# Performance work log

Hardware: AMD Instinct MI355X
Metric: run time of the kernel (lower is better)

Reference implementation:

```python
"""One layer of a hybrid causal decoder trunk with parallel gated token mixers.

Layer (pre-RMSNorm everywhere, residual stream x of shape (B, S, D_MODEL)):
  x = x + 1/2 * SwiGLU_1(RMSNorm(x))                        # macaron half-step FFN (before mixing)
  h = RMSNorm(x)
  [c_q | k_a | v_a | k_idx | w_idx | q_b | k_b | v_b | g_a | g_b] = h @ W_in   # single combined projection
  y_a = DSA sparse attention (lightning indexer -> top-k key gather, MQA keys/values,
        low-rank queries, QK-norm, rotary)                 # (B, S, 512)
  y_b = stick-breaking attention (no softmax, no positions, strictly causal)  # (B, S, 512)
  x = x + W_out( sigmoid(g_a) * (y_a @ W_oA) + sigmoid(g_b) * (y_b @ W_oB) )
  x = x + 1/2 * SwiGLU_2(RMSNorm(x))                        # macaron half-step FFN (after mixing)
Inputs: x (BATCH, SEQ, D_MODEL) float32, positions (BATCH, SEQ) int32, per-layer weights with a
leading DEPTH axis. Output: (BATCH, SEQ, D_MODEL).
"""
import jax, jax.numpy as jnp
from jax import lax
import numpy as np

D_MODEL = 1024
BATCH = 8
SEQ = 4096
DEPTH = 1

HEAD_DIM = 64
A_HEADS = 8
A_Q_RANK = 256
A_V_LATENT = 128
IDX_HEADS = 8
IDX_DIM = 64
B_HEADS = 8
D_FF = 2816
MAX_TOPK = 256
Q_BLOCK = 128
ROPE_THETA = 10000.0
EPS = 1e-6
A_WIDTH = A_HEADS * HEAD_DIM
B_WIDTH = B_HEADS * HEAD_DIM
IN_SPLITS = (A_Q_RANK, HEAD_DIM, A_V_LATENT, IDX_DIM, IDX_HEADS,
             B_WIDTH, B_WIDTH, B_WIDTH, D_MODEL, D_MODEL)
IN_COLS = sum(IN_SPLITS)


def rms_norm(x, g):
    xf = x.astype(jnp.float32)
    y = xf * lax.rsqrt(jnp.mean(xf * xf, axis=-1, keepdims=True) + EPS)
    return (y * g.astype(jnp.float32)).astype(x.dtype)


def swiglu(h, w_gate, w_up, w_down):
    return (jax.nn.silu(h @ w_gate) * (h @ w_up)) @ w_down


def rope_tables(positions, dim):
    inv_freq = ROPE_THETA ** (-jnp.arange(0, dim, 2, dtype=jnp.float32) / dim)
    ang = positions.astype(jnp.float32)[..., None] * inv_freq
    return jnp.cos(ang), jnp.sin(ang)


def apply_rope(x, cos, sin):
    xf = x.astype(jnp.float32)
    x1, x2 = jnp.split(xf, 2, axis=-1)
    return jnp.concatenate([x1 * cos - x2 * sin, x1 * sin + x2 * cos], axis=-1).astype(x.dtype)


def dsa_attention(q_a, k_a, v_a, q_idx, k_idx, w_idx, w_uv, top_k):
    bsz, seq = k_a.shape[0], k_a.shape[1]
    n_blocks = seq // Q_BLOCK
    key_pos = jnp.arange(seq)

    def block(i):
        q0 = i * Q_BLOCK
        qa = lax.dynamic_slice_in_dim(q_a, q0, Q_BLOCK, axis=1)
        qi = lax.dynamic_slice_in_dim(q_idx, q0, Q_BLOCK, axis=1)
        wi = lax.dynamic_slice_in_dim(w_idx, q0, Q_BLOCK, axis=1)
        t_pos = q0 + jnp.arange(Q_BLOCK)
        dots = jnp.einsum('bthd,bsd->bths', qi.astype(jnp.float32), k_idx.astype(jnp.float32))
        score = jnp.einsum('bths,bth->bts', jax.nn.relu(dots), wi.astype(jnp.float32))
        causal = key_pos[None, :] <= t_pos[:, None]
        score = jnp.where(causal[None], score, -jnp.inf)
        _, idx = lax.top_k(score, top_k)
        valid = idx <= t_pos[None, :, None]
        flat = idx.reshape(bsz, Q_BLOCK * top_k)[:, :, None]
        kg = jnp.take_along_axis(k_a, flat, axis=1).reshape(bsz, Q_BLOCK, top_k, HEAD_DIM)
        vg = jnp.take_along_axis(v_a, flat, axis=1).reshape(bsz, Q_BLOCK, top_k, A_V_LATENT)
        logits = jnp.einsum('bthd,btkd->bthk', qa.astype(jnp.float32), kg.astype(jnp.float32)) * (HEAD_DIM ** -0.5)
        logits = jnp.where(valid[:, :, None, :], logits, -jnp.inf)
        p = jax.nn.softmax(logits, axis=-1).astype(v_a.dtype)
        o_lat = jnp.einsum('bthk,btkc->bthc', p, vg)
        o = jnp.einsum('bthc,hcd->bthd', o_lat, w_uv)
        return o.reshape(bsz, Q_BLOCK, A_WIDTH)

    out = lax.map(block, jnp.arange(n_blocks))
    return out.transpose(1, 0, 2, 3).reshape(bsz, seq, A_WIDTH)


def stick_breaking_attention(q_b, k_b, v_b):
    bsz, seq = q_b.shape[0], q_b.shape[1]
    n_blocks = seq // Q_BLOCK
    key_pos = jnp.arange(seq)

    def block(i):
        q0 = i * Q_BLOCK
        qb = lax.dynamic_slice_in_dim(q_b, q0, Q_BLOCK, axis=1)
        t_pos = q0 + jnp.arange(Q_BLOCK)
        z = jnp.einsum('bthd,bshd->bhts', qb.astype(jnp.float32), k_b.astype(jnp.float32)) * (HEAD_DIM ** -0.5)
        strict = (key_pos[None, :] < t_pos[:, None])[None, None]
        log_not = jnp.where(strict, jax.nn.log_sigmoid(-z), 0.0)
        between = lax.cumsum(log_not, axis=3, reverse=True) - log_not
        log_a = jax.nn.log_sigmoid(z) + between
        a = jnp.where(strict, jnp.exp(log_a), 0.0).astype(v_b.dtype)
        o = jnp.einsum('bhts,bshd->bthd', a, v_b)
        return o.reshape(bsz, Q_BLOCK, B_WIDTH)

    out = lax.map(block, jnp.arange(n_blocks))
    return out.transpose(1, 0, 2, 3).reshape(bsz, seq, B_WIDTH)


def setup_inputs(seed: int = 0) -> dict:
    key = jax.random.key(seed)
    ks = jax.random.split(key, 24)
    f32 = jnp.float32

    def w(k, shape, fan_in):
        return jax.random.normal(k, shape, f32) * (fan_in ** -0.5)

    def gain(k, shape):
        return 1.0 + 0.02 * jax.random.normal(k, shape, f32)

    L = DEPTH
    return {
        'x': jax.random.normal(ks[0], (BATCH, SEQ, D_MODEL), f32),
        'positions': jnp.broadcast_to(jnp.arange(SEQ, dtype=jnp.int32), (BATCH, SEQ)),
        'g_ffn1': gain(ks[1], (L, D_MODEL)),
        'w1_gate': w(ks[2], (L, D_MODEL, D_FF), D_MODEL),
        'w1_up': w(ks[3], (L, D_MODEL, D_FF), D_MODEL),
        'w1_down': w(ks[4], (L, D_FF, D_MODEL), D_FF),
        'g_mix': gain(ks[5], (L, D_MODEL)),
        'w_in': w(ks[6], (L, D_MODEL, IN_COLS), D_MODEL),
        'g_cq': gain(ks[7], (L, A_Q_RANK)),
        'w_uq_a': w(ks[8], (L, A_Q_RANK, A_WIDTH), A_Q_RANK),
        'w_q_idx': w(ks[9], (L, A_Q_RANK, IDX_HEADS * IDX_DIM), A_Q_RANK),
        'g_q_a': gain(ks[10], (L, HEAD_DIM)),
        'g_k_a': gain(ks[11], (L, HEAD_DIM)),
        'w_uv_a': w(ks[12], (L, A_HEADS, A_V_LATENT, HEAD_DIM), A_V_LATENT),
        'w_o_a': w(ks[13], (L, A_WIDTH, D_MODEL), A_WIDTH),
        'w_o_b': w(ks[14], (L, B_WIDTH, D_MODEL), B_WIDTH),
        'w_out': w(ks[15], (L, D_MODEL, D_MODEL), D_MODEL),
        'g_ffn2': gain(ks[16], (L, D_MODEL)),
        'w2_gate': w(ks[17], (L, D_MODEL, D_FF), D_MODEL),
        'w2_up': w(ks[18], (L, D_MODEL, D_FF), D_MODEL),
        'w2_down': w(ks[19], (L, D_FF, D_MODEL), D_FF),
    }


def reference(x, positions, g_ffn1, w1_gate, w1_up, w1_down, g_mix, w_in, g_cq, w_uq_a, w_q_idx,
              g_q_a, g_k_a, w_uv_a, w_o_a, w_o_b, w_out, g_ffn2, w2_gate, w2_up, w2_down):
    bsz, seq, _ = x.shape
    top_k = min(MAX_TOPK, seq // 4)
    cos, sin = rope_tables(positions, HEAD_DIM)
    cos_h, sin_h = cos[:, :, None, :], sin[:, :, None, :]
    offsets = [int(o) for o in np.cumsum(IN_SPLITS)[:-1]]
    for l in range(DEPTH):
        x = x + 0.5 * swiglu(rms_norm(x, g_ffn1[l]), w1_gate[l], w1_up[l], w1_down[l])

        h = rms_norm(x, g_mix[l])
        proj = h @ w_in[l]
        (c_q, k_a, v_a, k_idx, w_idx, q_b, k_b, v_b, gate_a, gate_b) = jnp.split(proj, offsets, axis=-1)

        c_q = rms_norm(c_q, g_cq[l])
        q_a = (c_q @ w_uq_a[l]).reshape(bsz, seq, A_HEADS, HEAD_DIM)
        q_a = apply_rope(rms_norm(q_a, g_q_a[l]), cos_h, sin_h)
        k_a = apply_rope(rms_norm(k_a, g_k_a[l]), cos, sin)
        q_idx = apply_rope((c_q @ w_q_idx[l]).reshape(bsz, seq, IDX_HEADS, IDX_DIM), cos_h, sin_h)
        k_idx = apply_rope(k_idx, cos, sin)
        w_idx = w_idx * ((IDX_HEADS ** -0.5) * (IDX_DIM ** -0.5))
        y_a = dsa_attention(q_a, k_a, v_a, q_idx, k_idx, w_idx, w_uv_a[l], top_k)

        y_b = stick_breaking_attention(q_b.reshape(bsz, seq, B_HEADS, HEAD_DIM),
                                       k_b.reshape(bsz, seq, B_HEADS, HEAD_DIM),
                                       v_b.reshape(bsz, seq, B_HEADS, HEAD_DIM))

        merged = jax.nn.sigmoid(gate_a) * (y_a @ w_o_a[l]) + jax.nn.sigmoid(gate_b) * (y_b @ w_o_b[l])
        x = x + merged @ w_out[l]

        x = x + 0.5 * swiglu(rms_norm(x, g_ffn2[l]), w2_gate[l], w2_up[l], w2_down[l])
    return x
```

## Files before the change

### kernel.hip

```cpp
#include <hip/hip_runtime.h>
#include <hip/hip_cooperative_groups.h>
#include <stdint.h>
#include <stdio.h>
namespace cg = cooperative_groups;

#ifndef MULTI_LAUNCH
#define MULTI_LAUNCH 0
#endif

#define DI __device__ __forceinline__
typedef unsigned short bf16_t;
typedef __attribute__((ext_vector_type(8))) short bf16x8;
typedef __attribute__((ext_vector_type(16))) float f32x16;
typedef __attribute__((ext_vector_type(4))) float f32x4;
typedef __attribute__((ext_vector_type(4))) unsigned u32x4;
typedef __attribute__((ext_vector_type(2))) unsigned u32x2;

constexpr int T_ = 32768, S_ = 4096, D_ = 1024, FF = 2816;
constexpr int PA_LD = 1536;
constexpr int PA_KA = 256, PA_VA = 320, PA_KI = 448, PA_QB = 512, PA_KB = 1024;
constexpr float EPS = 1e-6f;
constexpr float LOG2E = 1.4426950408889634f;

constexpr size_t W1GU = 0;
constexpr size_t W1D = W1GU + (size_t)5632 * 1024;
constexpr size_t W2GU = W1D + (size_t)1024 * 2816;
constexpr size_t W2D = W2GU + (size_t)5632 * 1024;
constexpr size_t WIN = W2D + (size_t)1024 * 2816;
constexpr size_t WQ = WIN + (size_t)4096 * 1024;
constexpr size_t WUV = WQ + (size_t)1024 * 256;
constexpr size_t WOA = WUV + (size_t)512 * 128;
constexpr size_t WOB = WOA + (size_t)1024 * 512;
constexpr size_t WOUT = WOB + (size_t)1024 * 512;
constexpr size_t WB_ELEMS = WOUT + (size_t)1024 * 1024;
constexpr size_t OFF_WB = 0;
constexpr size_t OFF_H = (WB_ELEMS * 2 + 255) & ~(size_t)255;
constexpr size_t OFF_PA = OFF_H + (size_t)T_ * 1024 * 2;
constexpr size_t OFF_VT = OFF_PA + (size_t)T_ * PA_LD * 2;
constexpr size_t OFF_GATES = OFF_VT + (size_t)T_ * 512 * 2;
constexpr size_t OFF_SLAB = OFF_GATES + (size_t)T_ * 2048 * 2;
constexpr size_t OFF_WIDX = OFF_SLAB + (size_t)512 * 16 * 4096 * 4;
constexpr size_t OFF_ROPE = OFF_WIDX + (size_t)T_ * 8 * 4;
constexpr size_t OFF_CNT = OFF_ROPE + (size_t)T_ * 32 * 8;
constexpr size_t WS_NEED = OFF_CNT + 256 + 16384;
static_assert(WS_NEED <= (size_t)512 * 1024 * 1024, "workspace too large");
static_assert((size_t)T_ * FF * 2 <= OFF_SLAB - OFF_PA, "U must fit in PA+VT+GATES");

constexpr int SMEM_BYTES = 131072 + 2048;
__shared__ int g_sched[4];
constexpr int NTHR = 512, NWAVE = 8;

struct Params {
  const float* x; const int* pos;
  const float *g_ffn1, *w1g, *w1u, *w1d, *g_mix, *w_in, *g_cq, *w_uq, *w_qi, *g_qa, *g_ka, *w_uv, *w_oa, *w_ob, *w_out, *g_ffn2, *w2g, *w2u, *w2d;
  float* out;
  char* ws;
};

typedef __attribute__((ext_vector_type(2))) __bf16 bf16x2_t;
typedef __attribute__((ext_vector_type(2))) float f32x2_t;
DI unsigned pack2(float a, float b) { f32x2_t v = {a, b}; return __builtin_bit_cast(unsigned, __builtin_convertvector(v, bf16x2_t)); }
DI unsigned f2bf(float x) { return pack2(x, 0.f) & 0xffffu; }
DI float bf2f(unsigned v) { return __uint_as_float(v << 16); }
DI float bflo(unsigned v) { return __uint_as_float(v << 16); }
DI float bfhi(unsigned v) { return __uint_as_float(v & 0xffff0000u); }
DI float fexp2(float x) { return __builtin_amdgcn_exp2f(x); }
DI float frcp(float x) { return __builtin_amdgcn_rcpf(x); }
DI float wave_sum(float v) {
#pragma unroll
  for (int o = 32; o > 0; o >>= 1) v += __shfl_xor(v, o);
  return v;
}
#define MFMA32(a, b, c) __builtin_amdgcn_mfma_f32_32x32x16_bf16((a), (b), (c), 0, 0, 0)
#define MFMA16(a, b, c) __builtin_amdgcn_mfma_f32_16x16x32_bf16((a), (b), (c), 0, 0, 0)
DI bf16x8 ld_frag_g(const bf16_t* p) { return __builtin_bit_cast(bf16x8, *(const u32x4*)p); }
DI bf16x8 ld_frag_s(const char* p) { return __builtin_bit_cast(bf16x8, *(const u32x4*)p); }
DI int otid() { int t = threadIdx.x; asm volatile("" : "+v"(t)); return t; }
DI int owid(int tid) { return __builtin_amdgcn_readfirstlane(tid >> 6); }
DI int crow(int reg, int g) { return (reg & 3) + 8 * (reg >> 2) + 4 * g; }

DI const float* prep_col(const Params& p, int mat, int r, int& ld) {
  switch (mat) {
    case 0: case 2: {
      int j = r >> 8, q = r & 255; int half = q >> 7, c = q & 127;
      int n = j * 128 + c; ld = FF;
      const float* g = mat == 0 ? p.w1g : p.w2g; const float* u = mat == 0 ? p.w1u : p.w2u;
      return (half ? u : g) + n;
    }
    case 1: ld = D_; return p.w1d + r;
    case 3: ld = D_; return p.w2d + r;
    case 4: {
      ld = 4104;
      if (r < 512) return p.w_in + r;
      return p.w_in + r + 8;
    }
    case 5: {
      ld = 512;
      int T = r >> 8, q = r & 255; int hl = (q & 127) >> 5, d = (q >> 7) * 32 + (q & 31);
      int col = ((T & 1) * 4 + hl) * 64 + d;
      return (T < 2 ? p.w_uq : p.w_qi) + col;
    }
    case 6: { ld = 64; int h = r >> 6, d = r & 63; return p.w_uv + h * 8192 + d; }
    case 7: ld = D_; return p.w_oa + r;
    case 8: ld = D_; return p.w_ob + r;
    default: ld = D_; return p.w_out + r;
  }
}

DI void prep_transpose_tile(const Params& p, bool valid, int mat, int K, bf16_t* dst, int tile, float* lds, int t) {
  const int nkt = K >> 6;
  const int r0 = (tile / nkt) * 32, k0 = (tile % nkt) * 64;
  const int tx = t & 31, ty = t >> 5;
  if (valid) {
    int ld; const float* col = prep_col(p, mat, r0 + tx, ld);
#pragma unroll
    for (int i = 0; i < 8; ++i) {
      int k = k0 + ty + 8 * i;
      float v = 0.f;
      if (col) { v = col[(size_t)k * ld]; if (mat == 5) v *= p.g_cq[k]; }
      lds[tx * 65 + ty + 8 * i] = v;
    }
  }
  __syncthreads();
  if (valid) {
    const int row = t >> 3, kc = (t & 7) * 8;
    const float* s = lds + row * 65 + kc;
    u32x4 o; o[0] = pack2(s[0], s[1]); o[1] = pack2(s[2], s[3]); o[2] = pack2(s[4], s[5]); o[3] = pack2(s[6], s[7]);
    *(u32x4*)(dst + (size_t)(r0 + row) * K + k0 + kc) = o;
  }
  __syncthreads();
}

DI void rmsnorm_row(const float* __restrict__ xr, const float* __restrict__ g, bf16_t* __restrict__ o) {
  const int lane = otid() & 63;
  float4 v[4]; float ss = 0.f;
#pragma unroll
  for (int j = 0; j < 4; ++j) { v[j] = *(const float4*)(xr + lane * 4 + 256 * j); ss += v[j].x * v[j].x + v[j].y * v[j].y + v[j].z * v[j].z + v[j].w * v[j].w; }
  ss = wave_sum(ss);
  const float rs = rsqrtf(ss * (1.f / 1024.f) + EPS);
#pragma unroll
  for (int j = 0; j < 4; ++j) {
    float4 gg = *(const float4*)(g + lane * 4 + 256 * j);
    u32x2 w; w[0] = pack2(v[j].x * rs * gg.x, v[j].y * rs * gg.y); w[1] = pack2(v[j].z * rs * gg.z, v[j].w * rs * gg.w);
    *(u32x2*)(o + lane * 4 + 256 * j) = w;
  }
}

DI void phase_rmsnorm(const float* __restrict__ src, const float* __restrict__ g, bf16_t* __restrict__ dst) {
  const int wid = owid(otid());
  for (int it = blockIdx.x; it < T_ / NWAVE; it += gridDim.x) {
    int row = it * NWAVE + wid;
    rmsnorm_row(src + (size_t)row * D_, g, dst + (size_t)row * D_);
  }
}

DI void phase_rmsnorm_widx(const Params& p, char* smem) {
  const int tid = otid(), lane = tid & 63, wid = owid(tid);
  float* wl = (float*)smem;
  for (int e = tid; e < 8 * 1024; e += NTHR) { int k = e >> 3, h = e & 7; wl[h * 1024 + k] = p.w_in[(size_t)k * 4104 + 512 + h]; }
  __syncthreads();
  const float* src = p.out; const float* g = p.g_mix;
  bf16_t* dst = (bf16_t*)(p.ws + OFF_H);
  float* WI = (float*)(p.ws + OFF_WIDX);
  for (int it = blockIdx.x; it < T_ / NWAVE; it += gridDim.x) {
    const int row = it * NWAVE + wid;
    const float* xr = src + (size_t)row * D_;
    float4 v[4]; float ss = 0.f;
#pragma unroll
    for (int j = 0; j < 4; ++j) { v[j] = *(const float4*)(xr + lane * 4 + 256 * j); ss += v[j].x * v[j].x + v[j].y * v[j].y + v[j].z * v[j].z + v[j].w * v[j].w; }
    ss = wave_sum(ss);
    const float rs = rsqrtf(ss * (1.f / 1024.f) + EPS);
    float acc[8];
#pragma unroll
    for (int h = 0; h < 8; ++h) acc[h] = 0.f;
#pragma unroll
    for (int j = 0; j < 4; ++j) {
      float4 gg = *(const float4*)(g + lane * 4 + 256 * j);
      const float y0 = v[j].x * rs * gg.x, y1 = v[j].y * rs * gg.y, y2 = v[j].z * rs * gg.z, y3 = v[j].w * rs * gg.w;
      u32x2 w; w[0] = pack2(y0, y1); w[1] = pack2(y2, y3);
      *(u32x2*)(dst + (size_t)row * D_ + lane * 4 + 256 * j) = w;
#pragma unroll
      for (int h = 0; h < 8; ++h) {
        const f32x4 ww = *(const f32x4*)(wl + h * 1024 + lane * 4 + 256 * j);
        acc[h] += y0 * ww[0] + y1 * ww[1] + y2 * ww[2] + y3 * ww[3];
      }
    }
#pragma unroll
    for (int h = 0; h < 8; ++h) acc[h] = wave_sum(acc[h]);
    if (lane < 8) {
      float r = acc[0];
#pragma unroll
      for (int h = 1; h < 8; ++h) r = lane == h ? acc[h] : r;
      WI[(size_t)row * 8 + lane] = r * 0.04419417382415922f;
    }
  }
  __syncthreads();
}

DI void phase_prep(const Params& p, char* smem) {
  bf16_t* wb = (bf16_t*)(p.ws + OFF_WB);
  const int tid = otid(), vb = tid >> 8, t = tid & 255;
  float* lds = (float*)smem + vb * 2112;
  constexpr int c0 = 2816, c1 = c0 + 1408, c2 = c1 + 2816, c3 = c2 + 1408, c4 = c3 + 2048, c5 = c4 + 128, c6 = c5 + 32, c7 = c6 + 256, c8 = c7 + 256, c9 = c8 + 512;
  static_assert((c9 & 1) == 0, "pairs");
  for (int it0 = blockIdx.x; it0 < c9 / 2; it0 += gridDim.x) {
    const int it = it0 * 2 + vb;
    int mat, K, base; size_t off;
    if (it < c0) { mat = 0; K = 1024; base = 0; off = W1GU; }
    else if (it < c1) { mat = 1; K = 2816; base = c0; off = W1D; }
    else if (it < c2) { mat = 2; K = 1024; base = c1; off = W2GU; }
    else if (it < c3) { mat = 3; K = 2816; base = c2; off = W2D; }
    else if (it < c4) { mat = 4; K = 1024; base = c3; off = WIN; }
    else if (it < c5) { mat = 5; K = 256; base = c4; off = WQ; }
    else if (it < c6) { mat = 6; K = 128; base = c5; off = WUV; }
    else if (it < c7) { mat = 7; K = 512; base = c6; off = WOA; }
    else if (it < c8) { mat = 8; K = 512; base = c7; off = WOB; }
    else { mat = 9; K = 1024; base = c8; off = WOUT; }
    prep_transpose_tile(p, true, mat, K, wb + off, it - base, lds, t);
  }
  {
    const int wid = owid(tid);
    for (int it = blockIdx.x; it < T_ / NWAVE; it += gridDim.x) {
      int row = it * NWAVE + wid;
      rmsnorm_row(p.x + (size_t)row * D_, p.g_ffn1, (bf16_t*)(p.ws + OFF_H) + (size_t)row * D_);
    }
  }
  for (int it = blockIdx.x; it < T_ * 32 / NTHR; it += gridDim.x) {
    int e = it * NTHR + tid;
    int tok = e >> 5, i = e & 31;
    float inv_freq = exp2f(-(float)i * (13.287712379549449f / 32.f));
    float ang = (float)p.pos[tok] * inv_freq;
    double rev = (double)ang * 0.15915494309189535;
    rev -= floor(rev);
    float r = (float)rev;
    float2 cs; cs.x = __builtin_amdgcn_cosf(r); cs.y = __builtin_amdgcn_sinf(r);
    ((float2*)(p.ws + OFF_ROPE))[e] = cs;
  }
}

typedef f32x4 acc8p_t[2][2][4][2];
constexpr int G_BK = 64, G_HALF = 128, G_HT = G_HALF * G_BK;
DI int lds_byte(int r, int c) {
  int st = (r >> 4) * 2 + (c >> 5), rr = r & 15, cc = c & 31, ob = rr * 64 + cc * 2;
  return st * 1024 + (ob ^ (((ob >> 9) & 1) << 5));
}
DI void stage_rc(int b, int& R, int& C) {
  int st = b / 1024, sb = b % 1024, swz = sb ^ (((sb >> 9) & 1) << 5);
  R = (st >> 1) * 16 + swz / 64; C = (st & 1) * 32 + (swz % 64) / 2;
}
template <int LDA, int LDB, int NKT>
DI void gemm8p(const bf16_t* __restrict__ A, const bf16_t* __restrict__ Bt, char* smem, acc8p_t& acc) {
  static_assert(NKT >= 4 && (NKT % 2) == 0, "K tiles");
  bf16_t* shm = (bf16_t*)smem;
  const int tid = otid();
  const int wid = owid(tid), lane = tid & 63, wr = wid >> 2, wc = wid & 3, fr = lane & 15, fq = lane >> 4;
#define SA(b, h) (shm + ((b) * 2 + (h)) * G_HT)
#define SB(b, h) (shm + (4 + (b) * 2 + (h)) * G_HT)
  unsigned sofa[2], sofb[2];
#pragma unroll
  for (int _i = 0; _i < 2; ++_i) { int _r, _c; stage_rc(tid * 16 + _i * 8192, _r, _c); sofa[_i] = (unsigned)(_r * LDA + _c); sofb[_i] = (unsigned)(_r * LDB + _c); }
#define STAGE(P, BASE, LD, br, kt, SOF) do { const bf16_t* _ub = (BASE) + ((long)(br) * (LD) + (long)(kt) * G_BK);     \
    _Pragma("unroll") for (int _i = 0; _i < 2; ++_i) { \
      __builtin_amdgcn_global_load_lds((const unsigned*)(_ub + SOF[_i]), \
        (unsigned*)((char*)(P) + tid * 16 + _i * 8192), 16, 0, 0); } } while (0)
#define LDA_(dst, b, h) _Pragma("unroll") for (int m = 0; m < 4; ++m) _Pragma("unroll") for (int k = 0; k < 2; ++k) \
    dst[m][k] = *reinterpret_cast<const bf16x8*>((char*)SA(b, h) + lds_byte(wr * 64 + m * 16 + fr, k * 32 + fq * 8))
#define LDB_(dst, b, h) _Pragma("unroll") for (int n = 0; n < 2; ++n) _Pragma("unroll") for (int k = 0; k < 2; ++k) \
    dst[n][k] = *reinterpret_cast<const bf16x8*>((char*)SB(b, h) + lds_byte(wc * 32 + n * 16 + fr, k * 32 + fq * 8))
#define MMA(ai, bj, At_, Bt_) do { __builtin_amdgcn_s_setprio(1); \
    _Pragma("unroll") for (int m = 0; m < 4; ++m) _Pragma("unroll") for (int n = 0; n < 2; ++n) _Pragma("unroll") for (int k = 0; k < 2; ++k) \
      acc[ai][bj][m][n] = __builtin_amdgcn_mfma_f32_16x16x32_bf16(At_[m][k], Bt_[n][k], acc[ai][bj][m][n], 0, 0, 0); \
    __builtin_amdgcn_s_setprio(0); } while (0)
#define WAIT_V(n) asm volatile("s_waitcnt vmcnt(" #n ")" ::: "memory")
#define WAIT_L(n) asm volatile("s_waitcnt lgkmcnt(" #n ")" ::: "memory")
#define BAR __builtin_amdgcn_s_barrier()
#define SCHED __builtin_amdgcn_sched_barrier(0)
#pragma unroll
  for (int a = 0; a < 2; ++a)
#pragma unroll
    for (int b = 0; b < 2; ++b)
#pragma unroll
      for (int m = 0; m < 4; ++m)
#pragma unroll
        for (int n = 0; n < 2; ++n) acc[a][b][m][n] = f32x4{0.f, 0.f, 0.f, 0.f};
  bf16x8 At[4][2], B0[2][2], B1[2][2];
  constexpr int nt = NKT;
  WAIT_V(0);
  SCHED;
  STAGE(SB(0, 0), Bt, LDB, 0, 0, sofb); STAGE(SA(0, 0), A, LDA, 0, 0, sofa);
  STAGE(SB(0, 1), Bt, LDB, G_HALF, 0, sofb); STAGE(SA(0, 1), A, LDA, G_HALF, 0, sofa);
  if (wr == 1) BAR;
  WAIT_V(4); BAR;
  STAGE(SB(1, 0), Bt, LDB, 0, 1, sofb); STAGE(SA(1, 0), A, LDA, 0, 1, sofa); STAGE(SB(1, 1), Bt, LDB, G_HALF, 1, sofb);
  WAIT_V(6); BAR;
  for (int t = 0; t < nt - 2; t += 2) {
    LDB_(B0, 0, 0); SCHED; LDA_(At, 0, 0); STAGE(SA(1, 1), A, LDA, G_HALF, t + 1, sofa);
    WAIT_L(8); BAR; WAIT_L(0); MMA(0, 0, At, B0); BAR; SCHED;
    LDB_(B1, 0, 1); STAGE(SB(0, 0), Bt, LDB, 0, t + 2, sofb);
    BAR; WAIT_L(0); MMA(0, 1, At, B1); BAR;
    LDA_(At, 0, 1); STAGE(SA(0, 0), A, LDA, 0, t + 2, sofa);
    BAR; WAIT_L(0); MMA(1, 0, At, B0); BAR; SCHED;
    STAGE(SB(0, 1), Bt, LDB, G_HALF, t + 2, sofb);
    WAIT_V(6); BAR; MMA(1, 1, At, B1); BAR;
    LDB_(B0, 1, 0); SCHED; LDA_(At, 1, 0); STAGE(SA(0, 1), A, LDA, G_HALF, t + 2, sofa);
    WAIT_L(8); BAR; WAIT_L(0); MMA(0, 0, At, B0); BAR; SCHED;
    LDB_(B1, 1, 1); STAGE(SB(1, 0), Bt, LDB, 0, t + 3, sofb);
    BAR; WAIT_L(0); MMA(0, 1, At, B1); BAR;
    LDA_(At, 1, 1); STAGE(SA(1, 0), A, LDA, 0, t + 3, sofa);
    BAR; WAIT_L(0); MMA(1, 0, At, B0); BAR; SCHED;
    STAGE(SB(1, 1), Bt, LDB, G_HALF, t + 3, sofb);
    WAIT_V(6); BAR; MMA(1, 1, At, B1); BAR;
  }
  { LDB_(B0, 0, 0); LDA_(At, 0, 0); STAGE(SA(1, 1), A, LDA, G_HALF, nt - 1, sofa);
    BAR; WAIT_L(0); MMA(0, 0, At, B0); BAR;
    LDB_(B1, 0, 1); BAR; WAIT_L(0); MMA(0, 1, At, B1); BAR;
    LDA_(At, 0, 1); WAIT_V(4); BAR; WAIT_L(0); MMA(1, 0, At, B0); MMA(1, 1, At, B1); BAR; }
  { LDB_(B0, 1, 0); LDA_(At, 1, 0); WAIT_V(2); BAR; WAIT_L(0); MMA(0, 0, At, B0); BAR;
    LDB_(B1, 1, 1); WAIT_V(0); BAR; WAIT_L(0); MMA(0, 1, At, B1); BAR;
    LDA_(At, 1, 1); BAR; WAIT_L(0); MMA(1, 0, At, B0); MMA(1, 1, At, B1); BAR; }
  if (wr == 0) BAR;
#undef SA
#undef SB
#undef STAGE
#undef LDA_
#undef LDB_
#undef MMA
#undef WAIT_V
#undef WAIT_L
#undef BAR
#undef SCHED
}

DI int sched_tile(int it, int MT, int NT, int& mt, int& nt) {
  const int G = gridDim.x, b = blockIdx.x;
  const int per = G >> 3, pm = per >> 2;
  const int nfull = NT >> 2, w = NT & 3;
  if ((G & 31) == 0 && pm > 0 && (MT % pm) == 0 && w != 3 && (w == 0 || (MT % (per / w)) == 0)) {
    const int x = g_sched[0], j = g_sched[1];
    const int nsm = MT / pm;
    const int nmain = nsm * nfull;
    const int pm2 = w ? per / w : 1;
    const int ntail = w ? MT / pm2 : 0;
    const int st = it * 8 + x;
    if (st >= nmain + ntail) return -1;
    if (st < nmain) {
      const int sm = st / nfull, sn = st - sm * nfull;
// ... 421 lines not shown
#pragma unroll
      for (int ch = 0; ch < 4; ++ch) {
        if (nj > ch * 16) {
#pragma unroll
          for (int jj = 0; jj < 16; ++jj) c += (key[ch * 16 + jj] >= cand) ? 1 : 0;
        }
      }
      const int cnt = wave_count_sum(c);
      if (cnt >= 256) Tthr = cand;
      if (cnt == 256) { exact = true; break; }
    }
    unsigned Tgt;
    if (exact) { Tgt = Tthr - 1u; need = 0; }
    else {
      int c = 0;
#pragma unroll
      for (int j = 0; j < 64; ++j) c += (key[j] > Tthr) ? 1 : 0;
      Tgt = Tthr; need = 256 - wave_count_sum(c);
    }
    const unsigned long long lt_mask = (1ull << lane) - 1ull;
    int base = 0, ties = 0;
#pragma unroll
    for (int j = 0; j < 64; ++j) {
      if (j < nj) {
        const bool gt = key[j] > Tgt;
        const bool eq = (!exact) && (key[j] == Tthr);
        const unsigned long long meq = __ballot(eq);
        const int myrank = ties + __builtin_popcountll(meq & lt_mask);
        const bool sel = gt || (eq && myrank < need);
        ties += __builtin_popcountll(meq);
        const unsigned long long ms = __ballot(sel);
        const int pos = base + __builtin_popcountll(ms & lt_mask);
        if (sel && pos < 256) out[pos] = (unsigned short)(j * 64 + lane);
        base += __builtin_popcountll(ms);
      }
    }
  }
  __syncthreads();
}

DI void phase_sb_dummy(const Params& p, char* smem) {
  unsigned* cnt = (unsigned*)(p.ws + OFF_CNT) + 16;
  int* s_item = (int*)(smem + SMEM_BYTES - 16);
  while (true) {
    if (otid() == 0) *s_item = (int)atomicAdd(cnt, 1u);
    __syncthreads();
    const int item = *s_item;
    __syncthreads();
    if (item >= 64 * 16) break;
    int qb = 15 - (item >> 6), bh = item & 63;
    sb_item<true>(p, bh >> 3, bh & 7, qb, smem);
  }
}

template <bool IDX_ONLY>
DI void phase_mix(const Params& p, char* smem) {
  unsigned* cnt = (unsigned*)(p.ws + OFF_CNT) + (IDX_ONLY ? 8 : 0);
  int* s_item = (int*)(smem + SMEM_BYTES - 16);
  constexpr int NSB = 64 * 16, NIDX = 8 * 256;
  while (true) {
    if (otid() == 0) *s_item = (int)atomicAdd(cnt, 1u);
    __syncthreads();
    const int item = *s_item;
    __syncthreads();
    if (IDX_ONLY) { if (item >= NIDX) break; int qt = 255 - (item >> 3), b = item & 7; idx_item(p, b, qt, smem); continue; }
    if (item >= NSB + NIDX) break;
    if (item < NSB) {
      int qb = 15 - (item >> 6), bh = item & 63;
      sb_item<false>(p, bh >> 3, bh & 7, qb, smem);
    } else {
      int j = item - NSB;
      int qt = 255 - (j >> 3), b = j & 7;
      idx_item(p, b, qt, smem);
    }
  }
}

DI void phase_sparse(const Params& p, char* smem) {
  const bf16_t* PA = (const bf16_t*)(p.ws + OFF_PA);
  const bf16_t* QA = (const bf16_t*)(p.ws + OFF_H);
  bf16_t* YA = (bf16_t*)(p.ws + OFF_SLAB + (size_t)64 * 1024 * 1024);
  const bf16_t* WUVb = (const bf16_t*)(p.ws + OFF_WB) + WUV;
  const int tid = otid(), lane = tid & 63, wid = owid(tid), g4 = lane >> 4, c = lane & 15;
  float* Pl = (float*)(smem + wid * 9280);
  int* Il = (int*)(smem + wid * 9280 + 8192);
  float* Sl = (float*)(smem + wid * 9280 + 9216);
  float* Pq = Pl + g4 * 32 + c;
  char* OL = smem + 8 * 9280;
  const float sc2 = 0.125f * LOG2E;
  for (int it = blockIdx.x; it < T_ / 16; it += gridDim.x) {
    const int tok0 = it * 16;
    const int b = tok0 >> 12;
    for (int qi = 0; qi < 2; ++qi) {
      const int q = wid * 2 + qi;
      const int tok = tok0 + q, t = tok & (S_ - 1);
      const int nsel = t + 1 < 256 ? t + 1 : 256;
      const unsigned short* irow = (const unsigned short*)(PA + (size_t)tok * PA_LD);
#pragma unroll
      for (int j = 0; j < 4; ++j) { int e = j * 64 + lane; int v = irow[e]; Il[e] = e < nsel ? v : 0; }
      __syncthreads();
      bf16x8 qf0, qf1;
      {
        u32x4 z4 = {0u, 0u, 0u, 0u};
        qf0 = __builtin_bit_cast(bf16x8, z4); qf1 = qf0;
        if (c < 8) { const bf16_t* qp = QA + (size_t)tok * 512 + c * 64 + g4 * 8; qf0 = ld_frag_g(qp); qf1 = ld_frag_g(qp + 32); }
      }
      float m = -INFINITY;
#pragma nounroll
      for (int kg = 0; kg < 4; ++kg) {
        bf16x8 ka[4][2];
#pragma unroll
        for (int k4 = 0; k4 < 4; ++k4) {
          int key = (Il + c)[(kg * 4 + k4) * 16];
          const bf16_t* kp = PA + (size_t)(b * S_ + key) * PA_LD + PA_KA + g4 * 8;
          ka[k4][0] = ld_frag_g(kp); ka[k4][1] = ld_frag_g(kp + 32);
        }
#pragma unroll
        for (int k4 = 0; k4 < 4; ++k4) {
          f32x4 cc = {0.f, 0.f, 0.f, 0.f};
          cc = MFMA16(ka[k4][0], qf0, cc);
          cc = MFMA16(ka[k4][1], qf1, cc);
#pragma unroll
          for (int i = 0; i < 4; ++i) {
            const int ec = (kg * 4 + k4) * 16 + i;
            float v = ec + 4 * g4 < nsel ? cc[i] : -INFINITY;
            m = fmaxf(m, v);
            if (c < 8) Pq[ec * 8] = v;
          }
        }
        __builtin_amdgcn_sched_barrier(0);
      }
      m = fmaxf(m, __shfl_xor(m, 16)); m = fmaxf(m, __shfl_xor(m, 32));
      float sum = 0.f;
      if (c < 8) {
#pragma unroll 4
        for (int kt = 0; kt < 16; ++kt)
#pragma unroll
          for (int i = 0; i < 4; ++i) {
            const int ec = kt * 16 + i;
            float pv = fexp2((Pq[ec * 8] - m) * sc2);
            Pq[ec * 8] = pv; sum += pv;
          }
      }
      sum += __shfl_xor(sum, 16); sum += __shfl_xor(sum, 32);
      if (lane < 8) Sl[lane] = 1.f / sum;
      __syncthreads();
      f32x2_t acc[8];
#pragma unroll
      for (int hh = 0; hh < 8; ++hh) acc[hh] = f32x2_t{0.f, 0.f};
      const char* vrow = (const char*)(PA + (size_t)b * S_ * PA_LD + PA_VA);
      const unsigned voff = (unsigned)lane * 4u;
      const int nk16 = (nsel + 15) & ~15;
      unsigned va[16], vb[16];
#define PV_LOAD(dst, k0_) _Pragma("unroll") for (int kk = 0; kk < 16; ++kk) { \
          int key = __builtin_amdgcn_readfirstlane(Il[(k0_) + kk]); dst[kk] = *(const unsigned*)((vrow + (size_t)key * (PA_LD * 2)) + voff); }
#define PV_ACC(srcv, k0_) _Pragma("unroll") for (int kk = 0; kk < 16; ++kk) { \
          const f32x4 pa = *(const f32x4*)(Pl + ((k0_) + kk) * 8), pb = *(const f32x4*)(Pl + ((k0_) + kk) * 8 + 4); \
          const f32x2_t v2 = {bflo(srcv[kk]), bfhi(srcv[kk])}; \
          _Pragma("unroll") for (int hh = 0; hh < 4; ++hh) { acc[hh] += pa[hh] * v2; acc[hh + 4] += pb[hh] * v2; } }
      PV_LOAD(va, 0);
      for (int k0 = 0; k0 < nk16; k0 += 32) {
        const bool m1 = k0 + 16 < nk16, m2 = k0 + 32 < nk16;
        if (m1) { PV_LOAD(vb, k0 + 16); }
        PV_ACC(va, k0);
        if (m2) { PV_LOAD(va, k0 + 32); }
        if (m1) { PV_ACC(vb, k0 + 16); }
      }
#undef PV_LOAD
#undef PV_ACC
#pragma unroll
      for (int hh = 0; hh < 8; ++hh) { const float iv = Sl[hh]; *(unsigned*)(OL + q * 2064 + hh * 256 + lane * 4) = pack2(acc[hh][0] * iv, acc[hh][1] * iv); }
      __syncthreads();
    }
    {
      const int h = wid;
      bf16x8 af[4];
#pragma unroll
      for (int ks = 0; ks < 4; ++ks) af[ks] = ld_frag_s(OL + c * 2064 + h * 256 + (ks * 32 + g4 * 8) * 2);
#pragma nounroll
      for (int nt = 0; nt < 4; ++nt) {
        f32x4 cc = {0.f, 0.f, 0.f, 0.f};
        const bf16_t* wp = WUVb + (size_t)(h * 64 + nt * 16 + c) * 128 + g4 * 8;
#pragma unroll
        for (int ks = 0; ks < 4; ++ks) cc = MFMA16(af[ks], ld_frag_g(wp + ks * 32), cc);
#pragma unroll
        for (int i = 0; i < 4; ++i) YA[(size_t)(tok0 + 4 * g4 + i) * 512 + h * 64 + nt * 16 + c] = (bf16_t)f2bf(cc[i]);
      }
    }
    __syncthreads();
  }
}

DI void phase_merge(const Params& p, char* smem) {
  const bf16_t* YA = (const bf16_t*)(p.ws + OFF_SLAB + (size_t)64 * 1024 * 1024);
  const bf16_t* YB = (const bf16_t*)(p.ws + OFF_PA) + PA_QB;
  const bf16_t* Wa = (const bf16_t*)(p.ws + OFF_WB) + WOA;
  const bf16_t* Wb = (const bf16_t*)(p.ws + OFF_WB) + WOB;
  const bf16_t* GT = (const bf16_t*)(p.ws + OFF_GATES);
  bf16_t* MG = (bf16_t*)(p.ws + OFF_SLAB);
  for (int it = 0;; ++it) {
    int mt, nt; int s = sched_tile(it, 128, 4, mt, nt);
    if (s < 0) break; if (s == 0) continue;
    acc8p_t acc;
    gemm8p<512, 512, 8>(YA + (size_t)mt * 256 * 512, Wa + (size_t)nt * 256 * 512, smem, acc);
    EPI_IDS
    const unsigned goff = (unsigned)((wr * 64 + fq * 4) * 2048 + wc * 32 + fr);
    const unsigned loff = (unsigned)((wr * 64 + fq * 4) * D_ + wc * 32 + fr);
    const bf16_t* gp = GT + (size_t)(mt * 256) * 2048 + nt * 256;
    bf16_t* tp = MG + (size_t)(mt * 256) * D_ + nt * 256;
    EPI_FOR {
      const int lr = LROW(ai, m, j), lc = LCOL(bj, n);
      float ga = bf2f((gp + lr * 2048 + lc)[goff]);
      (tp + lr * D_ + lc)[loff] = (bf16_t)f2bf(ga * acc[ai][bj][m][n][j]);
    }
  }
  for (int it = 0;; ++it) {
    int mt, nt; int s = sched_tile(it, 128, 4, mt, nt);
    if (s < 0) break; if (s == 0) continue;
    acc8p_t acc;
    gemm8p<PA_LD, 512, 8>(YB + (size_t)mt * 256 * PA_LD, Wb + (size_t)nt * 256 * 512, smem, acc);
    EPI_IDS
    const unsigned goff = (unsigned)((wr * 64 + fq * 4) * 2048 + wc * 32 + fr);
    const unsigned loff = (unsigned)((wr * 64 + fq * 4) * D_ + wc * 32 + fr);
    const bf16_t* gp = GT + (size_t)(mt * 256) * 2048 + 1024 + nt * 256;
    bf16_t* tp = MG + (size_t)(mt * 256) * D_ + nt * 256;
    EPI_FOR {
      const int lr = LROW(ai, m, j), lc = LCOL(bj, n);
      float gb = bf2f((gp + lr * 2048 + lc)[goff]);
      bf16_t* e = (tp + lr * D_ + lc) + loff;
      *e = (bf16_t)f2bf(bf2f(*e) + gb * acc[ai][bj][m][n][j]);
    }
  }
}

DI void phase_outproj(const Params& p, char* smem) {
  const bf16_t* MG = (const bf16_t*)(p.ws + OFF_SLAB);
  const bf16_t* W = (const bf16_t*)(p.ws + OFF_WB) + WOUT;
  float* out = p.out;
  for (int it = 0;; ++it) {
    int mt, nt; int s = sched_tile(it, 128, 4, mt, nt);
    if (s < 0) break; if (s == 0) continue;
    acc8p_t acc;
    gemm8p<D_, D_, 16>(MG + (size_t)mt * 256 * D_, W + (size_t)nt * 256 * D_, smem, acc);
    EPI_IDS
    float* tp = out + (size_t)(mt * 256) * D_ + nt * 256;
    const unsigned loff = (unsigned)((wr * 64 + fq * 4) * D_ + wc * 32 + fr);
    EPI_FOR {
      const int ro = LROW(ai, m, j) * D_ + LCOL(bj, n);
      (tp + ro)[loff] = (tp + ro)[loff] + acc[ai][bj][m][n][j];
    }
  }
}

#define XB_TMO      128
// ... 21 lines not shown
  unsigned sum, cnt, mine, sp = 0u;
  for (;;) {
    sum = 0u; cnt = 0u; mine = 0u;
#pragma unroll
    for (unsigned j = 0; j < 16; ++j) { const unsigned c = xb_ld(&bar[XB_XCNT(j)]); sum += c; cnt += (c > 0u) ? 1u : 0u; mine = (j == x) ? c : mine; }
    if (sum == G) break;
    __builtin_amdgcn_s_sleep(1);
    if ((++sp & 255u) == 0u) { if (xb_ld(&bar[XB_TMO])) break; if (sp > XB_SPIN_CAP) { atomicAdd(&bar[XB_TMO], 1u); break; } }
  }
  nloc = mine > 0u ? mine : 1u; nx = cnt > 0u ? cnt : 1u;
}
DI void xcd_barrier(const XcdBarrier& b) {
  asm volatile("s_waitcnt vmcnt(0)" ::: "memory");
  __syncthreads();
  if (threadIdx.x == 0) {
    unsigned* bar = b.bar;
    __builtin_amdgcn_s_waitcnt(0);
    unsigned nloc = b.st[0], nx = b.st[1];
    if (nloc == 0u) { xcd_barrier_complete(bar, b.x, nloc, nx); b.st[0] = nloc; b.st[1] = nx; }
    const unsigned old = xb_add(&bar[XB_XSUB(b.x)], 1u);
    const unsigned gen = old / nloc;
    if (old + 1u == (gen + 1u) * nloc) {
      __builtin_amdgcn_fence(__ATOMIC_RELEASE, "agent");
      asm volatile("s_waitcnt vmcnt(0)" ::: "memory");
      const unsigned og = xb_add(&bar[XB_TOP], 1u);
      const unsigned tg = og / nx;
      if (og + 1u == (tg + 1u) * nx) xb_add(&bar[XB_TOPGEN], 1u);
      else XB_SPIN(xb_ld(&bar[XB_TOPGEN]) == tg, bar);
      __builtin_amdgcn_fence(__ATOMIC_ACQUIRE, "agent");
      xb_add(&bar[XB_XGEN(b.x)], 1u);
      asm volatile("s_waitcnt vmcnt(0)" ::: "memory");
    } else {
      XB_SPIN(xb_ld(&bar[XB_XGEN(b.x)]) == gen, bar);
      __builtin_amdgcn_fence(__ATOMIC_ACQUIRE, "agent");
      asm volatile("s_waitcnt vmcnt(0)" ::: "memory");
    }
  }
  __syncthreads();
}

DI void run_phase(const Params& p, int ph, char* smem) {
  switch (ph) {
    case 0: phase_prep(p, smem); break;
    case 1: phase_ffn_gu(p, W1GU, smem); break;
    case 2: phase_ffn_down(p, W1D, p.x, smem); break;
    case 3: phase_rmsnorm_widx(p, smem); break;
    case 4: phase_win(p, smem); break;
    case 5: phase_qproj(p, smem); break;
    case 6: phase_mix<false>(p, smem); break;
    case 13: phase_mix<true>(p, smem); break;
    case 14: phase_sb_dummy(p, smem); break;
    case 7: phase_sparse(p, smem); break;
    case 8: phase_merge(p, smem); break;
    case 9: phase_outproj(p, smem); break;
    case 10: phase_rmsnorm(p.out, p.g_ffn2, (bf16_t*)(p.ws + OFF_H)); break;
    case 11: phase_ffn_gu(p, W2GU, smem); break;
    case 12: phase_ffn_down(p, W2D, p.out, smem); break;
  }
}
constexpr int NPHASE = 13;

#if !MULTI_LAUNCH
__global__ void __launch_bounds__(512, 2) mega_kernel(Params p) {
  __shared__ __attribute__((aligned(16))) char smem[SMEM_BYTES];
  __shared__ uint4 xb_words;
  cg::grid_group grid = cg::this_grid();
  if (threadIdx.x == 0) xb_words = make_uint4(0u, 0u, 0u, 0u);
  __syncthreads();
  XcdBarrier xb = xcd_barrier_post((unsigned*)(p.ws + OFF_CNT + 256), (volatile LAS unsigned*)&xb_words);
  unsigned* bar0 = (unsigned*)(p.ws + OFF_CNT + 256);
  if (threadIdx.x == 0) g_sched[3] = (int)xb_add(&bar0[XB_XCNT(xb.x) + 16], 1u);
  grid.sync();
  if (threadIdx.x == 0) {
    const unsigned per = gridDim.x >> 3; bool ok = (gridDim.x & 7) == 0 && xb.x < 8;
    for (unsigned jx = 0; jx < 16; ++jx) { const unsigned c = xb_ld(&bar0[XB_XCNT(jx) + 16]); ok = ok && (c == (jx < 8 ? per : 0u)); }
    g_sched[0] = ok ? (int)xb.x : (int)(blockIdx.x & 7);
    g_sched[1] = ok ? g_sched[3] : (int)(blockIdx.x >> 3);
  }
  __syncthreads();
#pragma nounroll
  for (int ph = 0; ph < NPHASE; ++ph) {
    int phv = ph; asm volatile("" : "+s"(phv));
    run_phase(p, phv, smem);
    if (ph + 1 < NPHASE) xcd_barrier(xb);
  }
}
#else
template <int PH>
__global__ void __launch_bounds__(512, 2) phase_kernel(Params p) {
  __shared__ __attribute__((aligned(16))) char smem[SMEM_BYTES];
  if (threadIdx.x == 0) { g_sched[0] = blockIdx.x & 7; g_sched[1] = blockIdx.x >> 3; }
  __syncthreads();
  run_phase(p, PH, smem);
}
#ifndef PROBE_MASK
#define PROBE_MASK 0
#endif
template <int PH> static void launch_phases(const Params& p, hipStream_t stream) {
  hipLaunchKernelGGL(phase_kernel<PH>, dim3(256), dim3(NTHR), 0, stream, p);
  if constexpr (((PROBE_MASK >> PH) & 1) != 0 && PH != 6) hipLaunchKernelGGL(phase_kernel<PH>, dim3(256), dim3(NTHR), 0, stream, p);
  if constexpr (((PROBE_MASK >> PH) & 1) != 0 && PH == 6) hipLaunchKernelGGL(phase_kernel<13>, dim3(256), dim3(NTHR), 0, stream, p);
  if constexpr (((PROBE_MASK >> 14) & 1) != 0 && PH == 5) hipLaunchKernelGGL(phase_kernel<14>, dim3(256), dim3(NTHR), 0, stream, p);
  if constexpr (PH + 1 < NPHASE) launch_phases<PH + 1>(p, stream);
}
#endif

extern "C" void kernel_launch(void* const* d_in, const int* in_sizes, int n_in, void* d_out, int out_size, void* d_ws,
                              size_t ws_size, hipStream_t stream) {
  Params p{};
  p.x = (const float*)d_in[0]; p.pos = (const int*)d_in[1];
  p.g_ffn1 = (const float*)d_in[2]; p.w1g = (const float*)d_in[3]; p.w1u = (const float*)d_in[4]; p.w1d = (const float*)d_in[5];
  p.g_mix = (const float*)d_in[6]; p.w_in = (const float*)d_in[7]; p.g_cq = (const float*)d_in[8]; p.w_uq = (const float*)d_in[9];
  p.w_qi = (const float*)d_in[10]; p.g_qa = (const float*)d_in[11]; p.g_ka = (const float*)d_in[12]; p.w_uv = (const float*)d_in[13];
  p.w_oa = (const float*)d_in[14]; p.w_ob = (const float*)d_in[15]; p.w_out = (const float*)d_in[16]; p.g_ffn2 = (const float*)d_in[17];
  p.w2g = (const float*)d_in[18]; p.w2u = (const float*)d_in[19]; p.w2d = (const float*)d_in[20];
  p.out = (float*)d_out; p.ws = (char*)d_ws;
  if (ws_size < WS_NEED) { fprintf(stderr, "workspace too small: %zu < %zu\n", ws_size, (size_t)WS_NEED); return; }
  (void)hipMemsetAsync((char*)d_ws + OFF_CNT, 0, 256 + 16384, stream);
#if MULTI_LAUNCH
  launch_phases<0>(p, stream);
#else
  static int grid_blocks = 0;
  if (!grid_blocks) {
    int dev = 0, cus = 0, per_cu = 0;
    (void)hipGetDevice(&dev);
    (void)hipDeviceGetAttribute(&cus, hipDeviceAttributeMultiprocessorCount, dev);
    (void)hipOccupancyMaxActiveBlocksPerMultiprocessor(&per_cu, mega_kernel, NTHR, 0);
    if (per_cu > 1) per_cu = 1;
    grid_blocks = cus * per_cu;
    if (grid_blocks > 256) grid_blocks = 256;
  }
  void* args[] = {&p};
  hipError_t e = hipLaunchCooperativeKernel((void*)mega_kernel, dim3(grid_blocks), dim3(NTHR), args, 0, stream);
  if (e != hipSuccess) fprintf(stderr, "cooperative launch failed: %s (grid %d)\n", hipGetErrorString(e), grid_blocks);
#endif
}
```

Before: 3.839 ms.

## Fuse DSA softmax and PV into online-softmax MFMA loop with transposed LDS reads

Rewrites the DSA sparse attention inner loop to process selected keys in 32-key chunks with an online softmax. Each chunk stages the gathered V rows into LDS and uses ds_read_tr16 transposed reads to feed MFMA for P·V, replacing the separate score buffer, exp pass and scalar FMA accumulation. The weight-prep transpose tiles are enlarged to 128 K columns, the GEMM staging offsets are recomputed from a single base, and the barrier state is rebuilt on each phase to lower register pressure. The gain is fewer passes over scores and MFMA-based PV. The cost is extra LDS traffic per chunk and a rescale of the accumulators on every chunk.

Result: faster. 3.537 ms (-7.9%).

```diff
diff --git a/kernel.hip b/kernel.hip
--- a/kernel.hip
+++ b/kernel.hip
@@ -15,6 +15,7 @@
 typedef __attribute__((ext_vector_type(4))) float f32x4;
 typedef __attribute__((ext_vector_type(4))) unsigned u32x4;
 typedef __attribute__((ext_vector_type(2))) unsigned u32x2;
+typedef __attribute__((ext_vector_type(4))) short s16x4;
 
 constexpr int T_ = 32768, S_ = 4096, D_ = 1024, FF = 2816;
 constexpr int PA_LD = 1536;
@@ -108,25 +109,28 @@
 }
 
 DI void prep_transpose_tile(const Params& p, bool valid, int mat, int K, bf16_t* dst, int tile, float* lds, int t) {
-  const int nkt = K >> 6;
-  const int r0 = (tile / nkt) * 32, k0 = (tile % nkt) * 64;
+  const int nkt = K >> 7;
+  const int r0 = (tile / nkt) * 32, k0 = (tile % nkt) * 128;
   const int tx = t & 31, ty = t >> 5;
   if (valid) {
     int ld; const float* col = prep_col(p, mat, r0 + tx, ld);
 #pragma unroll
-    for (int i = 0; i < 8; ++i) {
+    for (int i = 0; i < 16; ++i) {
       int k = k0 + ty + 8 * i;
       float v = 0.f;
       if (col) { v = col[(size_t)k * ld]; if (mat == 5) v *= p.g_cq[k]; }
-      lds[tx * 65 + ty + 8 * i] = v;
+      lds[tx * 129 + ty + 8 * i] = v;
     }
   }
   __syncthreads();
   if (valid) {
-    const int row = t >> 3, kc = (t & 7) * 8;
-    const float* s = lds + row * 65 + kc;
-    u32x4 o; o[0] = pack2(s[0], s[1]); o[1] = pack2(s[2], s[3]); o[2] = pack2(s[4], s[5]); o[3] = pack2(s[6], s[7]);
-    *(u32x4*)(dst + (size_t)(r0 + row) * K + k0 + kc) = o;
+    const int row = t >> 3, kc = (t & 7) * 16;
+    const float* s = lds + row * 129 + kc;
+    u32x4 o0, o1;
+    o0[0] = pack2(s[0], s[1]); o0[1] = pack2(s[2], s[3]); o0[2] = pack2(s[4], s[5]); o0[3] = pack2(s[6], s[7]);
+    o1[0] = pack2(s[8], s[9]); o1[1] = pack2(s[10], s[11]); o1[2] = pack2(s[12], s[13]); o1[3] = pack2(s[14], s[15]);
+    u32x4* d = (u32x4*)(dst + (size_t)(r0 + row) * K + k0 + kc);
+    d[0] = o0; d[1] = o1;
   }
   __syncthreads();
 }
@@ -200,8 +204,8 @@
 DI void phase_prep(const Params& p, char* smem) {
   bf16_t* wb = (bf16_t*)(p.ws + OFF_WB);
   const int tid = otid(), vb = tid >> 8, t = tid & 255;
-  float* lds = (float*)smem + vb * 2112;
-  constexpr int c0 = 2816, c1 = c0 + 1408, c2 = c1 + 2816, c3 = c2 + 1408, c4 = c3 + 2048, c5 = c4 + 128, c6 = c5 + 32, c7 = c6 + 256, c8 = c7 + 256, c9 = c8 + 512;
+  float* lds = (float*)smem + vb * 4160;
+  constexpr int c0 = 1408, c1 = c0 + 704, c2 = c1 + 1408, c3 = c2 + 704, c4 = c3 + 1024, c5 = c4 + 64, c6 = c5 + 16, c7 = c6 + 128, c8 = c7 + 128, c9 = c8 + 256;
   static_assert((c9 & 1) == 0, "pairs");
   for (int it0 = blockIdx.x; it0 < c9 / 2; it0 += gridDim.x) {
     const int it = it0 * 2 + vb;
@@ -256,12 +260,11 @@
   const int wid = owid(tid), lane = tid & 63, wr = wid >> 2, wc = wid & 3, fr = lane & 15, fq = lane >> 4;
 #define SA(b, h) (shm + ((b) * 2 + (h)) * G_HT)
 #define SB(b, h) (shm + (4 + (b) * 2 + (h)) * G_HT)
-  unsigned sofa[2], sofb[2];
-#pragma unroll
-  for (int _i = 0; _i < 2; ++_i) { int _r, _c; stage_rc(tid * 16 + _i * 8192, _r, _c); sofa[_i] = (unsigned)(_r * LDA + _c); sofb[_i] = (unsigned)(_r * LDB + _c); }
+  unsigned sofa, sofb;
+  { int _r, _c; stage_rc(tid * 16, _r, _c); sofa = (unsigned)(_r * LDA + _c); sofb = (unsigned)(_r * LDB + _c); }
 #define STAGE(P, BASE, LD, br, kt, SOF) do { const bf16_t* _ub = (BASE) + ((long)(br) * (LD) + (long)(kt) * G_BK);     \
     _Pragma("unroll") for (int _i = 0; _i < 2; ++_i) { \
-      __builtin_amdgcn_global_load_lds((const unsigned*)(_ub + SOF[_i]), \
+      __builtin_amdgcn_global_load_lds((const unsigned*)((_ub + (long)_i * 64 * (LD)) + SOF), \
         (unsigned*)((char*)(P) + tid * 16 + _i * 8192), 16, 0, 0); } } while (0)
 #define LDA_(dst, b, h) _Pragma("unroll") for (int m = 0; m < 4; ++m) _Pragma("unroll") for (int k = 0; k < 2; ++k) \
     dst[m][k] = *reinterpret_cast<const bf16x8*>((char*)SA(b, h) + lds_byte(wr * 64 + m * 16 + fr, k * 32 + fq * 8))
@@ -849,15 +852,16 @@
   bf16_t* YA = (bf16_t*)(p.ws + OFF_SLAB + (size_t)64 * 1024 * 1024);
   const bf16_t* WUVb = (const bf16_t*)(p.ws + OFF_WB) + WUV;
   const int tid = otid(), lane = tid & 63, wid = owid(tid), g4 = lane >> 4, c = lane & 15;
-  float* Pl = (float*)(smem + wid * 9280);
-  int* Il = (int*)(smem + wid * 9280 + 8192);
-  float* Sl = (float*)(smem + wid * 9280 + 9216);
-  float* Pq = Pl + g4 * 32 + c;
-  char* OL = smem + 8 * 9280;
+  constexpr int WST = 10304;
+  char* Vl = smem + wid * WST;
+  int* Il = (int*)(smem + wid * WST + 9216);
+  char* OL = smem + 8 * WST;
   const float sc2 = 0.125f * LOG2E;
+  typedef __attribute__((address_space(3))) s16x4 lds_s16x4;
   for (int it = blockIdx.x; it < T_ / 16; it += gridDim.x) {
     const int tok0 = it * 16;
     const int b = tok0 >> 12;
+#pragma nounroll
     for (int qi = 0; qi < 2; ++qi) {
       const int q = wid * 2 + qi;
       const int tok = tok0 + q, t = tok & (S_ - 1);
@@ -872,71 +876,78 @@
         qf0 = __builtin_bit_cast(bf16x8, z4); qf1 = qf0;
         if (c < 8) { const bf16_t* qp = QA + (size_t)tok * 512 + c * 64 + g4 * 8; qf0 = ld_frag_g(qp); qf1 = ld_frag_g(qp + 32); }
       }
-      float m = -INFINITY;
+      f32x4 acc[8];
+#pragma unroll
+      for (int ct = 0; ct < 8; ++ct) acc[ct] = f32x4{0.f, 0.f, 0.f, 0.f};
+      float m = -INFINITY, sum = 0.f;
+      const int nch = (nsel + 31) >> 5;
+      const char* kbase = (const char*)(PA + (size_t)b * S_ * PA_LD);
 #pragma nounroll
-      for (int kg = 0; kg < 4; ++kg) {
-        bf16x8 ka[4][2];
-#pragma unroll
-        for (int k4 = 0; k4 < 4; ++k4) {
-          int key = (Il + c)[(kg * 4 + k4) * 16];
-          const bf16_t* kp = PA + (size_t)(b * S_ + key) * PA_LD + PA_KA + g4 * 8;
-          ka[k4][0] = ld_frag_g(kp); ka[k4][1] = ld_frag_g(kp + 32);
+      for (int ch = 0; ch < nch; ++ch) {
+        u32x4 vr[8];
+#pragma unroll
+        for (int r8 = 0; r8 < 8; ++r8) {
+          const int row = r8 * 4 + g4;
+          const int key = Il[ch * 32 + row];
+          vr[r8] = *(const u32x4*)(kbase + (size_t)key * (PA_LD * 2) + PA_VA * 2 + c * 16);
         }
-#pragma unroll
-        for (int k4 = 0; k4 < 4; ++k4) {
-          f32x4 cc = {0.f, 0.f, 0.f, 0.f};
-          cc = MFMA16(ka[k4][0], qf0, cc);
-          cc = MFMA16(ka[k4][1], qf1, cc);
+        f32x4 cc[2];
+#pragma unroll
+        for (int tt = 0; tt < 2; ++tt) {
+          const int key = Il[ch * 32 + tt * 16 + c];
+          const bf16_t* kp = (const bf16_t*)(kbase + (size_t)key * (PA_LD * 2)) + PA_KA + g4 * 8;
+          const bf16x8 ka0 = ld_frag_g(kp), ka1 = ld_frag_g(kp + 32);
+          f32x4 z = {0.f, 0.f, 0.f, 0.f};
+          z = MFMA16(ka0, qf0, z);
+          z = MFMA16(ka1, qf1, z);
+          cc[tt] = z;
+        }
+        float cmax = -INFINITY;
+#pragma unroll
+        for (int tt = 0; tt < 2; ++tt)
 #pragma unroll
           for (int i = 0; i < 4; ++i) {
-            const int ec = (kg * 4 + k4) * 16 + i;
-            float v = ec + 4 * g4 < nsel ? cc[i] : -INFINITY;
-            m = fmaxf(m, v);
-            if (c < 8) Pq[ec * 8] = v;
+            const int e = ch * 32 + tt * 16 + 4 * g4 + i;
+            const float v = e < nsel ? cc[tt][i] : -INFINITY;
+            cc[tt][i] = v; cmax = fmaxf(cmax, v);
+          }
+        cmax = fmaxf(cmax, __shfl_xor(cmax, 16)); cmax = fmaxf(cmax, __shfl_xor(cmax, 32));
+        const float mn = fmaxf(m, cmax);
+        const float alpha = fexp2((m - mn) * sc2);
+        m = mn;
+        float ps = 0.f; float pv[8];
+#pragma unroll
+        for (int tt = 0; tt < 2; ++tt)
+#pragma unroll
+          for (int i = 0; i < 4; ++i) { const float e2 = fexp2((cc[tt][i] - mn) * sc2); pv[tt * 4 + i] = e2; ps += e2; }
+        sum = sum * alpha + ps;
+        u32x4 pw; pw[0] = pack2(pv[0], pv[1]); pw[1] = pack2(pv[2], pv[3]); pw[2] = pack2(pv[4], pv[5]); pw[3] = pack2(pv[6], pv[7]);
+        const bf16x8 pf = __builtin_bit_cast(bf16x8, pw);
+#pragma unroll
+        for (int ct = 0; ct < 8; ++ct) acc[ct] *= alpha;
+#pragma unroll
+        for (int r8 = 0; r8 < 8; ++r8) *(u32x4*)(Vl + (r8 * 4 + g4) * 288 + c * 16) = vr[r8];
+        {
+          const int qq = c >> 2, pp = c & 3;
+          const char* vb0 = Vl + (4 * g4 + qq) * 288 + pp * 8;
+#pragma unroll
+          for (int ct = 0; ct < 8; ++ct) {
+            const s16x4 lo = __builtin_amdgcn_ds_read_tr16_b64_v4i16((lds_s16x4*)(vb0 + ct * 32));
+            const s16x4 hi = __builtin_amdgcn_ds_read_tr16_b64_v4i16((lds_s16x4*)(vb0 + 16 * 288 + ct * 32));
+            const bf16x8 af = __builtin_shufflevector(lo, hi, 0, 1, 2, 3, 4, 5, 6, 7);
+            acc[ct] = MFMA16(af, pf, acc[ct]);
           }
         }
-        __builtin_amdgcn_sched_barrier(0);
-      }
-      m = fmaxf(m, __shfl_xor(m, 16)); m = fmaxf(m, __shfl_xor(m, 32));
-      float sum = 0.f;
+      }
+      sum += __shfl_xor(sum, 16); sum += __shfl_xor(sum, 32);
+      const float inv = 1.f / sum;
       if (c < 8) {
-#pragma unroll 4
-        for (int kt = 0; kt < 16; ++kt)
-#pragma unroll
-          for (int i = 0; i < 4; ++i) {
-            const int ec = kt * 16 + i;
-            float pv = fexp2((Pq[ec * 8] - m) * sc2);
-            Pq[ec * 8] = pv; sum += pv;
-          }
-      }
-      sum += __shfl_xor(sum, 16); sum += __shfl_xor(sum, 32);
-      if (lane < 8) Sl[lane] = 1.f / sum;
-      __syncthreads();
-      f32x2_t acc[8];
-#pragma unroll
-      for (int hh = 0; hh < 8; ++hh) acc[hh] = f32x2_t{0.f, 0.f};
-      const char* vrow = (const char*)(PA + (size_t)b * S_ * PA_LD + PA_VA);
-      const unsigned voff = (unsigned)lane * 4u;
-      const int nk16 = (nsel + 15) & ~15;
-      unsigned va[16], vb[16];
-#define PV_LOAD(dst, k0_) _Pragma("unroll") for (int kk = 0; kk < 16; ++kk) { \
-          int key = __builtin_amdgcn_readfirstlane(Il[(k0_) + kk]); dst[kk] = *(const unsigned*)((vrow + (size_t)key * (PA_LD * 2)) + voff); }
-#define PV_ACC(srcv, k0_) _Pragma("unroll") for (int kk = 0; kk < 16; ++kk) { \
-          const f32x4 pa = *(const f32x4*)(Pl + ((k0_) + kk) * 8), pb = *(const f32x4*)(Pl + ((k0_) + kk) * 8 + 4); \
-          const f32x2_t v2 = {bflo(srcv[kk]), bfhi(srcv[kk])}; \
-          _Pragma("unroll") for (int hh = 0; hh < 4; ++hh) { acc[hh] += pa[hh] * v2; acc[hh + 4] += pb[hh] * v2; } }
-      PV_LOAD(va, 0);
-      for (int k0 = 0; k0 < nk16; k0 += 32) {
-        const bool m1 = k0 + 16 < nk16, m2 = k0 + 32 < nk16;
-        if (m1) { PV_LOAD(vb, k0 + 16); }
-        PV_ACC(va, k0);
-        if (m2) { PV_LOAD(va, k0 + 32); }
-        if (m1) { PV_ACC(vb, k0 + 16); }
-      }
-#undef PV_LOAD
-#undef PV_ACC
-#pragma unroll
-      for (int hh = 0; hh < 8; ++hh) { const float iv = Sl[hh]; *(unsigned*)(OL + q * 2064 + hh * 256 + lane * 4) = pack2(acc[hh][0] * iv, acc[hh][1] * iv); }
+#pragma unroll
+        for (int ct = 0; ct < 8; ++ct) {
+          u32x2 w; w[0] = pack2(acc[ct][0] * inv, acc[ct][1] * inv); w[1] = pack2(acc[ct][2] * inv, acc[ct][3] * inv);
+          *(u32x2*)(OL + q * 2064 + c * 256 + (ct * 16 + 4 * g4) * 2) = w;
+        }
+      }
       __syncthreads();
     }
     {
@@ -1124,7 +1135,7 @@
   for (int ph = 0; ph < NPHASE; ++ph) {
     int phv = ph; asm volatile("" : "+s"(phv));
     run_phase(p, phv, smem);
-    if (ph + 1 < NPHASE) xcd_barrier(xb);
+    if (ph + 1 < NPHASE) { XcdBarrier xb2; xb2.bar = (unsigned*)(p.ws + OFF_CNT + 256); xb2.x = xb_xcc_id(); xb2.st = (volatile LAS unsigned*)&xb_words; xcd_barrier(xb2); }
   }
 }
 #else
```
